# Kernel optimization log

Measured on AMD Instinct MI355X. Metric: run time of the kernel, lower is better.

## Reference

```python
import math
import jax, jax.numpy as jnp
from jax import lax

D_MODEL = 1024
BATCH = 4
SEQ = 4096
DEPTH = 1

MEM_LEN = 256
D_FF = 2752
MLA_HEADS = 4
MLA_Q_RANK = 384
MLA_KV_RANK = 256
MLA_NOPE = 128
MLA_ROPE = 64
MLA_V = 128
MLA_QK = MLA_NOPE + MLA_ROPE
MLA_WIDTH = MLA_HEADS * MLA_V
SSM_WIDTH = D_MODEL - MLA_WIDTH
SSM_GROUP = 16
SSM_GROUPS = SSM_WIDTH // SSM_GROUP
SSM_STATE = 64
DT_MIN = 1e-3
DT_MAX = 1e-1
XATTN_HEADS = 4
XATTN_HEAD_DIM = 128
XATTN_WIDTH = XATTN_HEADS * XATTN_HEAD_DIM
IN_SPLITS = [MLA_Q_RANK, MLA_Q_RANK + MLA_KV_RANK, MLA_Q_RANK + MLA_KV_RANK + MLA_ROPE]
IN_WIDTH = MLA_Q_RANK + MLA_KV_RANK + MLA_ROPE + SSM_WIDTH
Q_BLOCK = 128
ROPE_THETA = 10000.0
EPS = 1e-6


def rms_norm(x, g):
    xf = x.astype(jnp.float32)
    y = xf * lax.rsqrt(jnp.mean(xf * xf, axis=-1, keepdims=True) + EPS)
    return (y * g.astype(jnp.float32)).astype(x.dtype)


def swiglu(h, w_gate, w_up, w_down):
    return (jax.nn.silu(h @ w_gate) * (h @ w_up)) @ w_down


def rope(x, pos):
    half = x.shape[-1] // 2
    inv = ROPE_THETA ** (-jnp.arange(half, dtype=jnp.float32) / half)
    ang = (pos.astype(jnp.float32)[..., None] * inv)[:, :, None, :]
    cos, sin = jnp.cos(ang), jnp.sin(ang)
    x1 = x[..., :half].astype(jnp.float32)
    x2 = x[..., half:].astype(jnp.float32)
    return jnp.concatenate([x1 * cos - x2 * sin, x2 * cos + x1 * sin], axis=-1).astype(x.dtype)


def causal_block_attention(q, k, v):
    B, S, H, Dk = q.shape
    Dv = v.shape[-1]
    nb = S // Q_BLOCK
    scale = Dk ** -0.5
    qb = q.reshape(B, nb, Q_BLOCK, H, Dk).transpose(1, 0, 2, 3, 4)
    kpos = jnp.arange(S)

    def one_block(args):
        q_blk, i = args
        s = jnp.einsum('bqhd,bkhd->bhqk', q_blk, k).astype(jnp.float32) * scale
        qpos = i * Q_BLOCK + jnp.arange(Q_BLOCK)
        s = jnp.where(qpos[:, None] >= kpos[None, :], s, -jnp.inf)
        p = jax.nn.softmax(s, axis=-1).astype(v.dtype)
        return jnp.einsum('bhqk,bkhd->bqhd', p, v)

    out = lax.map(one_block, (qb, jnp.arange(nb)))
    return out.transpose(1, 0, 2, 3, 4).reshape(B, S, H, Dv)


def mla_mixer(c_q_in, c_kv_in, k_r, pos, q_norm, w_uq, kv_norm, w_ukv, qk_norm_q, qk_norm_k):
    B, S, _ = c_q_in.shape
    c_q = rms_norm(c_q_in, q_norm)
    q = (c_q @ w_uq).reshape(B, S, MLA_HEADS, MLA_QK)
    c_kv = rms_norm(c_kv_in, kv_norm)
    kv = (c_kv @ w_ukv).reshape(B, S, MLA_HEADS, MLA_NOPE + MLA_V)
    k_nope, v = kv[..., :MLA_NOPE], kv[..., MLA_NOPE:]
    k_rope = jnp.broadcast_to(k_r[:, :, None, :], (B, S, MLA_HEADS, MLA_ROPE))
    k = jnp.concatenate([k_nope, k_rope], axis=-1)
    q = rms_norm(q, qk_norm_q)
    k = rms_norm(k, qk_norm_k)
    q = jnp.concatenate([q[..., :MLA_NOPE], rope(q[..., MLA_NOPE:], pos)], axis=-1)
    k = jnp.concatenate([k[..., :MLA_NOPE], rope(k[..., MLA_NOPE:], pos)], axis=-1)
    o = causal_block_attention(q, k, v)
    return o.reshape(B, S, MLA_WIDTH)


def _complex_linear_combine(e1, e2):
    a1r, a1i, b1r, b1i = e1
    a2r, a2i, b2r, b2i = e2
    ar = a2r * a1r - a2i * a1i
    ai = a2r * a1i + a2i * a1r
    br = a2r * b1r - a2i * b1i + b2r
    bi = a2r * b1i + a2i * b1r + b2i
    return (ar, ai, br, bi)


def s5_mixer(u, a_re, a_im, log_dt, b_re, b_im, c_re, c_im, d, w_glu, b_glu):
    B, S, _ = u.shape
    f32 = jnp.float32
    uf = u.astype(f32).reshape(B, S, SSM_GROUPS, SSM_GROUP)
    lr, li = a_re.astype(f32), a_im.astype(f32)
    dt = jnp.exp(log_dt.astype(f32))[:, None]
    decay = jnp.exp(lr * dt)
    ar = decay * jnp.cos(li * dt)
    ai = decay * jnp.sin(li * dt)
    den = lr * lr + li * li
    nr = ar - 1.0
    coef_r = (nr * lr + ai * li) / den
    coef_i = (ai * lr - nr * li) / den
    br, bi = b_re.astype(f32), b_im.astype(f32)
    bbar_r = coef_r[..., None] * br - coef_i[..., None] * bi
    bbar_i = coef_r[..., None] * bi + coef_i[..., None] * br
    bu_r = jnp.einsum('bsgh,gph->bsgp', uf, bbar_r)
    bu_i = jnp.einsum('bsgh,gph->bsgp', uf, bbar_i)
    ar_t = jnp.broadcast_to(ar, bu_r.shape)
    ai_t = jnp.broadcast_to(ai, bu_r.shape)
    _, _, xr, xi = lax.associative_scan(_complex_linear_combine, (ar_t, ai_t, bu_r, bu_i), axis=1)
    y = (jnp.einsum('bsgp,ghp->bsgh', xr, c_re.astype(f32))
         - jnp.einsum('bsgp,ghp->bsgh', xi, c_im.astype(f32))
         + d.astype(f32) * uf)
    y = y.reshape(B, S, SSM_WIDTH)
    g = jax.nn.gelu(y)
    out = g * jax.nn.sigmoid(g @ w_glu.astype(f32) + b_glu.astype(f32))
    return out.astype(u.dtype)


def memory_cross_attention(h, mem, mem_norm, w_q, w_kv, qn, kn, w_o):
    B, S, _ = h.shape
    M = mem.shape[1]
    q = (h @ w_q).reshape(B, S, XATTN_HEADS, XATTN_HEAD_DIM)
    m = rms_norm(mem, mem_norm)
    kv = (m @ w_kv).reshape(B, M, 2, XATTN_HEADS, XATTN_HEAD_DIM)
    k, v = kv[:, :, 0], kv[:, :, 1]
    q = rms_norm(q, qn)
    k = rms_norm(k, kn)
    s = jnp.einsum('bshd,bmhd->bhsm', q, k).astype(jnp.float32) * (XATTN_HEAD_DIM ** -0.5)
    p = jax.nn.softmax(s, axis=-1).astype(v.dtype)
    o = jnp.einsum('bhsm,bmhd->bshd', p, v).reshape(B, S, XATTN_WIDTH)
    return o @ w_o


def setup_inputs(seed: int = 0) -> dict:
    key = jax.random.key(seed)
    ks = iter(jax.random.split(key, 48))
    f32 = jnp.float32

    def nrm(shape):
        return jax.random.normal(next(ks), (DEPTH,) + shape, f32)

    def w(shape, fan_in):
        return nrm(shape) * (fan_in ** -0.5)

    def gain(dim):
        return 1.0 + 0.02 * nrm((dim,))

    x = jax.random.normal(next(ks), (BATCH, SEQ, D_MODEL), f32)
    mem = jax.random.normal(next(ks), (BATCH, MEM_LEN, D_MODEL), f32)
    positions = (jax.random.randint(next(ks), (BATCH, 1), 0, 1024, jnp.int32)
                 + jnp.arange(SEQ, dtype=jnp.int32)[None, :])
    ffn1_norm = gain(D_MODEL)
    ffn1_w_gate = w((D_MODEL, D_FF), D_MODEL)
    ffn1_w_up = w((D_MODEL, D_FF), D_MODEL)
    ffn1_w_down = w((D_FF, D_MODEL), D_FF)
    mix_norm = gain(D_MODEL)
    w_in = w((D_MODEL, IN_WIDTH), D_MODEL)
    mla_q_norm = gain(MLA_Q_RANK)
    mla_w_uq = w((MLA_Q_RANK, MLA_HEADS * MLA_QK), MLA_Q_RANK)
    mla_kv_norm = gain(MLA_KV_RANK)
    mla_w_ukv = w((MLA_KV_RANK, MLA_HEADS * (MLA_NOPE + MLA_V)), MLA_KV_RANK)
    mla_qk_norm_q = gain(MLA_QK)
    mla_qk_norm_k = gain(MLA_QK)
    n = jnp.arange(SSM_STATE, dtype=f32)
    ssm_a_re = -0.5 + 0.01 * nrm((SSM_GROUPS, SSM_STATE))
    ssm_a_im = math.pi * n + 0.01 * nrm((SSM_GROUPS, SSM_STATE))
    ssm_log_dt = jax.random.uniform(next(ks), (DEPTH, SSM_GROUPS), f32, math.log(DT_MIN), math.log(DT_MAX))
    ssm_b_re = nrm((SSM_GROUPS, SSM_STATE, SSM_GROUP)) * (0.5 / SSM_GROUP) ** 0.5
    ssm_b_im = nrm((SSM_GROUPS, SSM_STATE, SSM_GROUP)) * (0.5 / SSM_GROUP) ** 0.5
    ssm_c_re = nrm((SSM_GROUPS, SSM_GROUP, SSM_STATE)) * (0.5 / SSM_STATE) ** 0.5
    ssm_c_im = nrm((SSM_GROUPS, SSM_GROUP, SSM_STATE)) * (0.5 / SSM_STATE) ** 0.5
    ssm_d = nrm((SSM_GROUPS, SSM_GROUP))
    ssm_w_glu = w((SSM_WIDTH, SSM_WIDTH), SSM_WIDTH)
    ssm_b_glu = 0.01 * nrm((SSM_WIDTH,))
    out_norm_mla = gain(MLA_WIDTH)
    out_norm_ssm = gain(SSM_WIDTH)
    w_o = w((MLA_WIDTH + SSM_WIDTH, D_MODEL), MLA_WIDTH + SSM_WIDTH)
    xattn_norm = gain(D_MODEL)
    mem_norm = gain(D_MODEL)
    xattn_w_q = w((D_MODEL, XATTN_WIDTH), D_MODEL)
    xattn_w_kv = w((D_MODEL, 2 * XATTN_WIDTH), D_MODEL)
    xattn_q_norm = gain(XATTN_HEAD_DIM)
    xattn_k_norm = gain(XATTN_HEAD_DIM)
    xattn_w_o = w((XATTN_WIDTH, D_MODEL), XATTN_WIDTH)
    ffn2_norm = gain(D_MODEL)
    ffn2_w_gate = w((D_MODEL, D_FF), D_MODEL)
    ffn2_w_up = w((D_MODEL, D_FF), D_MODEL)
    ffn2_w_down = w((D_FF, D_MODEL), D_FF)
    return {
        'x': x, 'mem': mem, 'positions': positions,
        'ffn1_norm': ffn1_norm, 'ffn1_w_gate': ffn1_w_gate, 'ffn1_w_up': ffn1_w_up, 'ffn1_w_down': ffn1_w_down,
        'mix_norm': mix_norm, 'w_in': w_in,
        'mla_q_norm': mla_q_norm, 'mla_w_uq': mla_w_uq, 'mla_kv_norm': mla_kv_norm, 'mla_w_ukv': mla_w_ukv,
        'mla_qk_norm_q': mla_qk_norm_q, 'mla_qk_norm_k': mla_qk_norm_k,
        'ssm_a_re': ssm_a_re, 'ssm_a_im': ssm_a_im, 'ssm_log_dt': ssm_log_dt,
        'ssm_b_re': ssm_b_re, 'ssm_b_im': ssm_b_im, 'ssm_c_re': ssm_c_re, 'ssm_c_im': ssm_c_im,
        'ssm_d': ssm_d, 'ssm_w_glu': ssm_w_glu, 'ssm_b_glu': ssm_b_glu,
        'out_norm_mla': out_norm_mla, 'out_norm_ssm': out_norm_ssm, 'w_o': w_o,
        'xattn_norm': xattn_norm, 'mem_norm': mem_norm, 'xattn_w_q': xattn_w_q, 'xattn_w_kv': xattn_w_kv,
        'xattn_q_norm': xattn_q_norm, 'xattn_k_norm': xattn_k_norm, 'xattn_w_o': xattn_w_o,
        'ffn2_norm': ffn2_norm, 'ffn2_w_gate': ffn2_w_gate, 'ffn2_w_up': ffn2_w_up, 'ffn2_w_down': ffn2_w_down,
    }


def reference(x, mem, positions,
              ffn1_norm, ffn1_w_gate, ffn1_w_up, ffn1_w_down,
              mix_norm, w_in,
              mla_q_norm, mla_w_uq, mla_kv_norm, mla_w_ukv, mla_qk_norm_q, mla_qk_norm_k,
              ssm_a_re, ssm_a_im, ssm_log_dt, ssm_b_re, ssm_b_im, ssm_c_re, ssm_c_im,
              ssm_d, ssm_w_glu, ssm_b_glu,
              out_norm_mla, out_norm_ssm, w_o,
              xattn_norm, mem_norm, xattn_w_q, xattn_w_kv, xattn_q_norm, xattn_k_norm, xattn_w_o,
              ffn2_norm, ffn2_w_gate, ffn2_w_up, ffn2_w_down):
    for l in range(DEPTH):
        x = x + 0.5 * swiglu(rms_norm(x, ffn1_norm[l]), ffn1_w_gate[l], ffn1_w_up[l], ffn1_w_down[l])
        h = rms_norm(x, mix_norm[l])
        proj = h @ w_in[l]
        c_q_in, c_kv_in, k_r, u = jnp.split(proj, IN_SPLITS, axis=-1)
        y_mla = mla_mixer(c_q_in, c_kv_in, k_r, positions, mla_q_norm[l], mla_w_uq[l],
                          mla_kv_norm[l], mla_w_ukv[l], mla_qk_norm_q[l], mla_qk_norm_k[l])
        y_ssm = s5_mixer(u, ssm_a_re[l], ssm_a_im[l], ssm_log_dt[l], ssm_b_re[l], ssm_b_im[l],
                         ssm_c_re[l], ssm_c_im[l], ssm_d[l], ssm_w_glu[l], ssm_b_glu[l])
        y = jnp.concatenate([rms_norm(y_mla, out_norm_mla[l]), rms_norm(y_ssm, out_norm_ssm[l])], axis=-1)
        x = x + y @ w_o[l]
# ... rest of the reference not shown
```

## Files before the change

### kernel.hip

```cpp
#include <hip/hip_runtime.h>
#include <cstdint>
#include <cstdio>

typedef unsigned short bf16_t;
typedef short bf16x8 __attribute__((ext_vector_type(8)));
typedef short bf16x4 __attribute__((ext_vector_type(4)));
typedef float f32x4 __attribute__((ext_vector_type(4)));
typedef float f32x16 __attribute__((ext_vector_type(16)));
typedef unsigned u32x2 __attribute__((ext_vector_type(2)));
typedef unsigned u32x4 __attribute__((ext_vector_type(4)));

constexpr int BATCH = 4, SEQ = 4096, DM = 1024, T = BATCH * SEQ, MEML = 256, TM = BATCH * MEML;
constexpr int DFF = 2752, DFFP = 2816, NUP = 2 * DFFP;
constexpr int NIN = 1280;
constexpr int PQ = 0, PKR = 384, PKV = 512, PU = 768;
constexpr int QRANK = 384, KVRANK = 256, NH = 4, DQK = 192, DNOPE = 128, DROPE = 64, DV = 128;
constexpr int SSMW = 512, SG = 32, SP = 64;
constexpr float EPS = 1e-6f;
constexpr float LOG2E = 1.4426950408889634f;
constexpr float QSCALE = 0.07216878364870322f * LOG2E;
constexpr float XSCALE = 0.08838834764831845f * LOG2E;

constexpr size_t MiB = 1u << 20;
constexpr size_t WS_CTL = 0;
// ... 84 lines not shown
        case 4: return WDesc{FI(8), nullptr, 1216, DM, WB(WS_WINT), NIN, DM, FI(7), FI(7), DM, 2, 1216, 0};
        case 5: return WDesc{FI(10), nullptr, 768, QRANK, WB(WS_WUQT), 1024, QRANK, FI(9), FI(9), QRANK, 3, 768, 0};
        case 6: return WDesc{FI(12), nullptr, 1024, KVRANK, WB(WS_WUKVT), 1024, KVRANK, FI(11), FI(11), KVRANK, 0, 1024, 0};
        case 7: return WDesc{FI(23), nullptr, 512, 512, WB(WS_WGLUT), 512, 512, nullptr, nullptr, 0, 0, 512, 0};
        case 8: return WDesc{FI(27), nullptr, DM, DM, WB(WS_WOT), DM, DM, FI(25), FI(26), 512, 0, DM, 0};
        case 9: return WDesc{FI(30), nullptr, 512, DM, WB(WS_WXQT), 512, DM, FI(28), FI(28), DM, 0, 512, 0};
        case 10: return WDesc{FI(31), nullptr, DM, DM, WB(WS_WXKVT), DM, DM, FI(29), FI(29), DM, 0, DM, 0};
        default: return WDesc{FI(34), nullptr, DM, 512, WB(WS_WXOT), DM, 512, nullptr, nullptr, 0, 0, DM, 0};
    }
#undef FI
#undef WB
}
__device__ __forceinline__ int wmat_tiles(int m) {
    switch (m) { case 0: case 1: return (NUP / 64) * (DM / 64); case 2: case 3: return (DM / 64) * (DFFP / 64); case 4: return (NIN / 64) * (DM / 64); case 5: return 16 * (QRANK / 64);
        case 6: return 16 * (KVRANK / 64); case 7: return 64; case 8: return 256; case 9: return 8 * 16; case 10: return 256; default: return 16 * 8; }
}
constexpr int WTILES_TOTAL = 2 * (NUP / 64) * (DM / 64) + 2 * (DM / 64) * (DFFP / 64) + (NIN / 64) * (DM / 64) + 16 * (QRANK / 64) + 16 * (KVRANK / 64) + 64 + 256 + 128 + 256 + 128;
__device__ __forceinline__ void convert_tile_load(const WDesc& d, int nc, int kc, int vtid, float* tile, int& valid) {
    const float* src0; const float* src1; const int c0 = src_chunk_col(d, 2 * nc, src0), c1 = src_chunk_col(d, 2 * nc + 1, src1); const int k0 = 64 * kc;
    valid = (k0 < d.Ksrc) ? ((c0 >= 0 ? 1 : 0) | (c1 >= 0 ? 2 : 0)) : 0;
    if (valid) {
        for (int e = vtid; e < 64 * 64; e += 256) { const int kk = e >> 6, nn = e & 63; const int k = k0 + kk; const int sub = nn >> 5; const int cc = sub ? c1 : c0; const float* src = sub ? src1 : src0;
            float gg = 1.f; if (d.g) gg = (k < d.gsplit) ? d.g[k] : d.g2[k - d.gsplit];
            tile[kk * 65 + nn] = (cc >= 0) ? src[(size_t)k * d.ldw + cc + (nn & 31)] * gg : 0.f; }
    }
}
__device__ __forceinline__ void convert_tile_store(const WDesc& d, int nc, int kc, int vtid, const float* tile, int valid) {
    const int k0 = 64 * kc;
    for (int e = vtid; e < 64 * 8; e += 256) { const int nn = e >> 3, ch = e & 7;
        u32x4 o = {0u, 0u, 0u, 0u};
        if (valid) { o.x = pk2(tile[(8 * ch + 0) * 65 + nn], tile[(8 * ch + 1) * 65 + nn]); o.y = pk2(tile[(8 * ch + 2) * 65 + nn], tile[(8 * ch + 3) * 65 + nn]);
                     o.z = pk2(tile[(8 * ch + 4) * 65 + nn], tile[(8 * ch + 5) * 65 + nn]); o.w = pk2(tile[(8 * ch + 6) * 65 + nn], tile[(8 * ch + 7) * 65 + nn]); }
        *(u32x4*)(d.dst + (size_t)(64 * nc + nn) * d.K + k0 + 8 * ch) = o; }
}
__device__ __forceinline__ void convert_item_wave(const WDesc& d, int nc, int kc, int lane, LAS float* scr) {
    const float* src; const int col0 = src_chunk_col(d, nc, src); const int k0 = 64 * kc, n0 = 32 * nc; const int c = lane & 7;
    if (col0 < 0 || k0 >= d.Ksrc) {
#pragma unroll
        for (int j = 0; j < 4; ++j) { const int n = (lane >> 3) + 8 * j; *(u32x4*)(d.dst + (size_t)(n0 + n) * d.K + k0 + 8 * c) = (u32x4){0u, 0u, 0u, 0u}; }
        return; }
    const float* sp = src + (size_t)(k0 + (lane >> 3)) * d.ldw + col0 + 4 * c;
    f32x4 v[8]; float gg[8];
#pragma unroll
    for (int i = 0; i < 8; ++i) { v[i] = *(const f32x4*)(sp + (size_t)(8 * i) * d.ldw); const int k = k0 + (lane >> 3) + 8 * i; gg[i] = d.g ? ((k < d.gsplit) ? d.g[k] : d.g2[k - d.gsplit]) : 1.f; }
#pragma unroll
    for (int i = 0; i < 8; ++i) { LAS float* w = scr + ((lane >> 3) + 8 * i) * 33 + 4 * c; w[0] = v[i][0] * gg[i]; w[1] = v[i][1] * gg[i]; w[2] = v[i][2] * gg[i]; w[3] = v[i][3] * gg[i]; }
    asm volatile("s_waitcnt lgkmcnt(0)" ::: "memory");
#pragma unroll
    for (int j = 0; j < 4; ++j) { const int n = (lane >> 3) + 8 * j; const LAS float* s = scr + (8 * c) * 33 + n;
        u32x4 o; o.x = pk2(s[0 * 33], s[1 * 33]); o.y = pk2(s[2 * 33], s[3 * 33]); o.z = pk2(s[4 * 33], s[5 * 33]); o.w = pk2(s[6 * 33], s[7 * 33]);
        *(u32x4*)(d.dst + (size_t)(n0 + n) * d.K + k0 + 8 * c) = o; }
    asm volatile("s_waitcnt lgkmcnt(0)" ::: "memory");
}
constexpr int NCONV_ITEMS = 2 * WTILES_TOTAL, NROW_ITEMS = T / 8, NMEM_ITEMS = TM / 8, NROPE_ITEMS = T * 32 / 512, NP0_ITEMS = NCONV_ITEMS + NROW_ITEMS + NMEM_ITEMS + NROPE_ITEMS;
constexpr int CW_Q0 = 64;
__device__ __forceinline__ void row_to_bf16(const float* x, bf16_t* out, float* ss4, int row, int lane) {
    const f32x4* xr = (const f32x4*)(x + (size_t)row * DM) + lane; float s = 0.f;
    unsigned long long* o8 = (unsigned long long*)(out + (size_t)row * DM) + lane;
#pragma unroll
    for (int j = 0; j < 4; ++j) { const f32x4 v = xr[64 * j]; s += dot4(v); o8[64 * j] = (unsigned long long)pk2(v[0], v[1]) | ((unsigned long long)pk2(v[2], v[3]) << 32); }
    s = wave_sum(s);
    if (lane < 4) ss4[row * 4 + lane] = lane == 0 ? s : 0.f;
}
__device__ __forceinline__ void rope_entry(const int* pos, float2* tab, int idx) {
    const int t = idx >> 5, i = idx & 31;
    const double inv = exp2(-(double)i / 32.0 * 13.287712379549449);
    double a = (double)pos[t] * inv; a -= 6.283185307179586 * rint(a / 6.283185307179586);
    float s, c; sincosf((float)a, &s, &c); tab[idx] = make_float2(c, s);
}

__device__ __forceinline__ float rs_from4(const float* ss4, int row, float invc) { const f32x4 s = *(const f32x4*)(ss4 + 4 * row); return rsqrtf(((s[0] + s[1]) + (s[2] + s[3])) * invc + EPS); }

namespace pg8 {
#define PG8_LAS __attribute__((address_space(3)))
constexpr int BM = 256, BK = 64, HALF = 128, HTB = HALF * BK * 2, STAGE_BYTES = 8 * HTB, NXCD = 8, WGM = 8;
__host__ __device__ __forceinline__ int lds_byte(int r, int c) { const int st = (r >> 4) * 2 + (c >> 5), rr = r & 15, cc = c & 31, ob = rr * 64 + cc * 2; return st * 1024 + (ob ^ (((ob >> 9) & 1) << 5)); }
__host__ __device__ __forceinline__ void stage_rc(int b, int& R, int& C) { const int st = b / 1024, sb = b % 1024, swz = sb ^ (((sb >> 9) & 1) << 5); R = (st >> 1) * 16 + swz / 64; C = (st & 1) * 32 + (swz % 64) / 2; }
__host__ __device__ __forceinline__ int perm32(int rho) { const int n = rho >> 4, i = rho & 15; return 8 * (i >> 2) + 4 * n + (i & 3); }
struct Unit { int pm, pn; };
struct Gemm { const bf16_t* A; const bf16_t* Bt; int lda; int K; int M, N; };
struct StaticOrder {
    int nM, nN, nwg, G, c;
    __device__ void init(int M, int N, int G_, int c_) { nM = M / BM; nN = N / BM; nwg = nM * nN; G = G_; c = c_; }
    __device__ bool next(int i, Unit& u) const {
        const long L = (long)i * G + c; if (c < 0 || L >= nwg) return false;
        int wgid = (int)L; { const int q = nwg / NXCD, r = nwg % NXCD, xcd = wgid % NXCD, off = wgid / NXCD; wgid = (xcd < r ? xcd * (q + 1) : r * (q + 1) + (xcd - r) * q) + off; }
        const int nig = WGM * nN, gid = wgid / nig, fm = gid * WGM, gsz = (nM - fm) < WGM ? (nM - fm) : WGM;
        u.pm = fm + ((wgid % nig) % gsz); u.pn = (wgid % nig) / gsz; return true;
    }
};
template <class Epi>
__device__ __forceinline__ void gemm_phase(int tid, PG8_LAS unsigned char* lds, PG8_LAS float* scr, const Gemm g, const StaticOrder& S, const Epi& E) {
    const int wid = __builtin_amdgcn_readfirstlane(tid >> 6), lane = tid & 63, wr = wid >> 2, wc = wid & 3, fr = lane & 15, fq = lane >> 4;
    const int K = g.K, nt = K / BK;
    unsigned voffA[2], voffB[2];
#pragma unroll
    for (int i = 0; i < 2; ++i) { int R, C; stage_rc(tid * 16 + i * 8192, R, C); const int Rb = Epi::PERM ? ((R & ~31) + perm32(R & 31)) : R;
        voffA[i] = (unsigned)(R * g.lda + C) * 2u; voffB[i] = (unsigned)(Rb * K + C) * 2u; }
    const size_t kstep = (size_t)(BK * 2);
    const size_t hstepA = (size_t)HALF * g.lda * 2, hstepB = (size_t)HALF * K * 2;
    const size_t tstepA = 2 * hstepA, tstepB = 2 * hstepB;
    const unsigned ldsw = (unsigned)wid * 1024u;
    const int aoff = lds_byte(wr * 64 + fr, fq * 8), boff = lds_byte(wc * 32 + fr, fq * 8);
#define PG8_SA(b, h) (((b) * 2 + (h)) * HTB)
#define PG8_SB(b, h) ((4 + (b) * 2 + (h)) * HTB)
#define PG8_STAGE(bufoff, gbase, voff) do { _Pragma("unroll") for (int _i = 0; _i < 2; ++_i) \
        __builtin_amdgcn_global_load_lds((const unsigned*)((const char*)(gbase) + (voff)[_i]), (PG8_LAS unsigned*)(lds + (bufoff) + ldsw + _i * 8192), 16, 0, 0); } while (0)
// ... 479 lines not shown
__device__ __forceinline__ void pow_entry(float lr, float li, double dt, int n, float& re, float& im) {
    double a = (double)li * dt * (double)n; a -= 6.283185307179586 * rint(a * 0.15915494309189535); float sn, cs; __sincosf((float)a, &sn, &cs); const float mag = __expf((float)((double)lr * dt * (double)n)); re = mag * cs; im = mag * sn;
}
__device__ __forceinline__ void ssm_tables_item(int item, int tid, unsigned char* ldsb, unsigned char* ws) {
    const int g = item >> 3, part = item & 7;
    float2* pw = (float2*)ldsb;
    float2* bb = pw + 64 * 33;
    float2* cc = bb + 64 * 16;
    const float* a_re = EFI(15); const float* a_im = EFI(16); const float* log_dt = EFI(17);
    const double dt = exp((double)log_dt[g]);
    for (int e = tid; e < 64 * 33; e += NTHREADS_C) { const int p = e / 33, n = e % 33; float re, im; pow_entry(a_re[g * SP + p], a_im[g * SP + p], dt, n, re, im); pw[e] = make_float2(re, im); }
    { const float* b_re = EFI(18); const float* b_im = EFI(19);
      for (int e = tid; e < 64 * 16; e += NTHREADS_C) { const int p = e >> 4, h = e & 15; const float lr = a_re[g * SP + p], li = a_im[g * SP + p];
        float ar, ai; pow_entry(lr, li, dt, 1, ar, ai); const float den = lr * lr + li * li, nr = ar - 1.f;
        const float cr = (nr * lr + ai * li) / den, ci = (ai * lr - nr * li) / den; const float br = b_re[(g * SP + p) * 16 + h], bi = b_im[(g * SP + p) * 16 + h];
        bb[e] = make_float2(cr * br - ci * bi, cr * bi + ci * br); } }
    { const float* c_re = EFI(20); const float* c_im = EFI(21);
      for (int e = tid; e < 16 * 64; e += NTHREADS_C) cc[e] = make_float2(c_re[g * 16 * SP + e], c_im[g * 16 * SP + e]); }
    __syncthreads();
    if (part < 4) {
        const int hh = tid & 255, h = hh >> 4, h2 = hh & 15, tau0 = 8 * part + 4 * (tid >> 8);
        float acc[4];
#pragma unroll
        for (int j = 0; j < 4; ++j) acc[j] = 0.f;
        for (int p = 0; p < 64; ++p) { const float2 b = bb[p * 16 + h2], cv = cc[h * 64 + p];
#pragma unroll
            for (int j = 0; j < 4; ++j) { const float2 w = pw[p * 33 + tau0 + j]; const float wr = w.x * b.x - w.y * b.y, wi = w.x * b.y + w.y * b.x; acc[j] += cv.x * wr - cv.y * wi; } }
        if (tau0 == 0 && h == h2) acc[0] += EFI(22)[g * 16 + h];
        bf16_t* KT = EB16(WS_KT) + (size_t)g * 8192;
#pragma unroll
        for (int j = 0; j < 4; ++j) KT[((tau0 + j) * 16 + h) * 16 + h2] = (bf16_t)f2bf(acc[j]);
    } else if (part < 6) {
        bf16_t* BsT = EB16(WS_BST) + (size_t)g * 65536; const int k = tid, s = k >> 4, h2 = k & 15;
        for (int n = 64 * (part - 4); n < 64 * (part - 3); ++n) { const int p = n & 63; const float2 w = pw[p * 33 + 31 - s], b = bb[p * 16 + h2];
            const float v = (n < 64) ? (w.x * b.x - w.y * b.y) : (w.x * b.y + w.y * b.x); BsT[n * 512 + k] = (bf16_t)f2bf(v); }
    } else {
        bf16_t* CmT = EB16(WS_CMT) + (size_t)g * 65536; const int k = tid & 127, p = k & 63;
        for (int j = 0; j < 64; ++j) { const int n = 256 * (part - 6) + (tid >> 7) + 4 * j, t = n >> 4, h = n & 15; const float2 w = pw[p * 33 + t + 1], cv = cc[h * 64 + p];
            const float v = (k < 64) ? (cv.x * w.x - cv.y * w.y) : -(cv.x * w.y + cv.y * w.x); CmT[n * 128 + k] = (bf16_t)f2bf(v); }
    }
    __syncthreads();
}
__device__ __forceinline__ float gelu_tanh(float y) { const float z = 0.7978845608028654f * (y + 0.044715f * y * y * y); return y / (1.f + __expf(-2.f * z)); }
__device__ __forceinline__ void ssm_unit(int bg, int tid, LAS unsigned char* L, unsigned char* ws) {
    const int b = bg >> 5, g = bg & 31, lane = tid & 63, wid = __builtin_amdgcn_readfirstlane(tid >> 6), fr = lane & 15, fq = lane >> 4;
    const bf16_t* U = EB16(WS_U) + (size_t)b * SEQ * SSMW + g * 16;
    const bf16_t* BsT = EB16(WS_BST) + (size_t)g * 65536; const bf16_t* CmT = EB16(WS_CMT) + (size_t)g * 65536;
    bf16_t* Gout = EB16(WS_G) + (size_t)b * SEQ * SSMW + g * 16;
    { const u32x4* src = (const u32x4*)(EB16(WS_KT) + (size_t)g * 8192); LAS u32x4* dst = (LAS u32x4*)(L + SSM_KTL); dst[tid] = src[tid]; dst[tid + NTHREADS_C] = src[tid + NTHREADS_C]; }
    float xr = 0.f, xi = 0.f, Ar = 0.f, Ai = 0.f;
    if (wid == 0) pow_entry(EFI(15)[g * SP + lane], EFI(16)[g * SP + lane], exp((double)EFI(17)[g]), 32, Ar, Ai);
    const int tl0 = wid, tl1 = 15 - wid, tl2 = 16 + wid, tl3 = 31 - wid;
#define SSM_T(tt) ((tt) == 0 ? tl0 : (tt) == 1 ? tl1 : (tt) == 2 ? tl2 : tl3)
#pragma unroll 1
    for (int hf = 0; hf < 2; ++hf) {
#pragma unroll
        for (int i = 0; i < 4; ++i) { const int row = tid + NTHREADS_C * i; const u32x4* s = (const u32x4*)(U + (size_t)(hf * 2048 + row) * SSMW); LAS unsigned char* d = L + SSM_UL + (row >> 5) * SSM_UL_STRIDE + (row & 31) * 32;
            const u32x4 v0 = s[0], v1 = s[1]; *(LAS u32x4*)d = v0; *(LAS u32x4*)(d + 16) = v1; }
        __syncthreads();
        { f32x4 sacc[4];
#pragma unroll
          for (int mf = 0; mf < 4; ++mf) sacc[mf] = (f32x4){0.f, 0.f, 0.f, 0.f};
#pragma unroll 1
          for (int ks = 0; ks < 16; ++ks) { const bf16x8 bfr = *(const bf16x8*)(BsT + (size_t)(16 * wid + fr) * 512 + 32 * ks + 8 * fq);
#pragma unroll
              for (int mf = 0; mf < 4; ++mf) { const bf16x8 afr = *(const LAS bf16x8*)(L + SSM_UL + (16 * mf + fr) * SSM_UL_STRIDE + (2 * ks + (fq >> 1)) * 32 + (fq & 1) * 16);
                  sacc[mf] = __builtin_amdgcn_mfma_f32_16x16x32_bf16(bfr, afr, sacc[mf], 0, 0, 0); } }
#pragma unroll
          for (int mf = 0; mf < 4; ++mf) *(LAS f32x4*)(L + SSM_SL + ((16 * mf + fr) * 128 + 16 * wid + 4 * fq) * 4) = sacc[mf]; }
        __syncthreads();
        if (wid == 0) { const LAS float* S = (const LAS float*)(L + SSM_SL);
#pragma unroll 2
            for (int c = 0; c < 64; ++c) { LAS bf16_t* xp = (LAS bf16_t*)(L + SSM_XPL + c * SSM_XP_STRIDE); xp[lane] = (bf16_t)f2bf(xr); xp[64 + lane] = (bf16_t)f2bf(xi);
                const float sr = S[c * 128 + lane], si = S[c * 128 + 64 + lane]; const float nr = Ar * xr - Ai * xi + sr, ni = Ar * xi + Ai * xr + si; xr = nr; xi = ni; } }
        f32x4 acc[4][4];
#pragma unroll
        for (int tt = 0; tt < 4; ++tt)
#pragma unroll
            for (int mf = 0; mf < 4; ++mf) acc[tt][mf] = (f32x4){0.f, 0.f, 0.f, 0.f};
#pragma unroll 1
        for (int ks = 0; ks < 16; ++ks) { if (2 * ks > tl3) break;
            bf16x8 afr[4];
#pragma unroll
            for (int mf = 0; mf < 4; ++mf) afr[mf] = *(const LAS bf16x8*)(L + SSM_UL + (16 * mf + fr) * SSM_UL_STRIDE + (2 * ks + (fq >> 1)) * 32 + (fq & 1) * 16);
#pragma unroll
            for (int tt = 0; tt < 4; ++tt) { const int t = SSM_T(tt);
                if (2 * ks <= t) { const int tau = t - 2 * ks - (fq >> 1); bf16x8 bfr = {0, 0, 0, 0, 0, 0, 0, 0};
                    if (tau >= 0) bfr = *(const LAS bf16x8*)(L + SSM_KTL + ((tau * 16 + fr) * 16 + 8 * (fq & 1)) * 2);
#pragma unroll
                    for (int mf = 0; mf < 4; ++mf) acc[tt][mf] = __builtin_amdgcn_mfma_f32_16x16x32_bf16(bfr, afr[mf], acc[tt][mf], 0, 0, 0); } } }
        __syncthreads();
#pragma unroll 1
        for (int ks = 0; ks < 4; ++ks) { bf16x8 afr[4];
#pragma unroll
            for (int mf = 0; mf < 4; ++mf) afr[mf] = *(const LAS bf16x8*)(L + SSM_XPL + (16 * mf + fr) * SSM_XP_STRIDE + (32 * ks + 8 * fq) * 2);
#pragma unroll
            for (int tt = 0; tt < 4; ++tt) { const int t = SSM_T(tt); const bf16x8 bfr = *(const bf16x8*)(CmT + (size_t)(t * 16 + fr) * 128 + 32 * ks + 8 * fq);
#pragma unroll
                for (int mf = 0; mf < 4; ++mf) acc[tt][mf] = __builtin_amdgcn_mfma_f32_16x16x32_bf16(bfr, afr[mf], acc[tt][mf], 0, 0, 0); } }
#pragma unroll
        for (int tt = 0; tt < 4; ++tt) { const int t = SSM_T(tt);
#pragma unroll
            for (int mf = 0; mf < 4; ++mf) { f32x4 v = acc[tt][mf];
#pragma unroll
                for (int i = 0; i < 4; ++i) v[i] = gelu_tanh(v[i]);
                st_bf4(Gout + (size_t)(hf * 2048 + (16 * mf + fr) * 32 + t) * SSMW + 4 * fq, v); } }
        __syncthreads();
    }
#undef SSM_T
}

constexpr int NWAVES = 8, NTHREADS = NWAVES * 64;
constexpr int RING_BYTES = 131072, LDSCTL_OFF = RING_BYTES, MISC_OFF = LDSCTL_OFF + 320, SCR_OFF = RING_BYTES + 1024, LDS_BYTES = 163840;
constexpr size_t CTL_ZERO_BYTES = 64 * 1024;
constexpr int CW_BAR = 1024;
#define RLX_AGENT __ATOMIC_RELAXED, __HIP_MEMORY_SCOPE_AGENT
#define XB_TMO      128
#define XB_XCNT(j)  (256  + 64 * (j))
#define XB_XSUB(j)  (1280 + 64 * (j))
#define XB_XGEN(j)  (2304 + 64 * (j))
#define XB_TOP      3328
#define XB_TOPGEN   3392
#define XCD_BAR_WORDS 3456
#define XB_SPIN_CAP (1u << 24)
static_assert((CW_BAR + XCD_BAR_WORDS) * 4 <= (int)CTL_ZERO_BYTES, "barrier words inside the memset region");
__device__ __forceinline__ unsigned xb_ld(unsigned* p)              { return __hip_atomic_load(p, __ATOMIC_RELAXED, __HIP_MEMORY_SCOPE_AGENT); }
__device__ __forceinline__ unsigned xb_add(unsigned* p, unsigned v) { return __hip_atomic_fetch_add(p, v, __ATOMIC_RELAXED, __HIP_MEMORY_SCOPE_AGENT); }
__device__ __forceinline__ unsigned xb_xcc_id() { return (unsigned)__builtin_amdgcn_s_getreg((3 << 11) | 20) & 0xFu; }
#define XB_SPIN(cond, bar) do { unsigned _sp = 0; while (cond) { __builtin_amdgcn_s_sleep(1); \
    if ((++_sp & 255u) == 0u) { if (xb_ld(&(bar)[XB_TMO])) break; if (_sp > XB_SPIN_CAP) { atomicAdd(&(bar)[XB_TMO], 1u); break; } } } } while (0)
struct XcdBarrier { unsigned* bar; unsigned x; volatile LAS unsigned* st; };
__device__ __forceinline__ XcdBarrier xcd_barrier_post(unsigned* bar, volatile LAS unsigned* st) {
    XcdBarrier b; b.bar = bar; b.x = xb_xcc_id(); b.st = st;
    if (threadIdx.x == 0) (void)xb_add(&bar[XB_XCNT(b.x)], 1u);
    return b;
}
__device__ __forceinline__ void xcd_barrier_complete(unsigned* bar, unsigned x, unsigned& nloc, unsigned& nx) {
    const unsigned G = gridDim.x * gridDim.y * gridDim.z;
    unsigned sum, cnt, mine, sp = 0u;
    for (;;) {
        sum = 0u; cnt = 0u; mine = 0u;
#pragma unroll
        for (unsigned j = 0; j < 16; ++j) { const unsigned c = xb_ld(&bar[XB_XCNT(j)]); sum += c; cnt += (c > 0u) ? 1u : 0u; mine = (j == x) ? c : mine; }
        if (sum == G) break;
        __builtin_amdgcn_s_sleep(1);
        if ((++sp & 255u) == 0u) { if (xb_ld(&bar[XB_TMO])) break; if (sp > XB_SPIN_CAP) { atomicAdd(&bar[XB_TMO], 1u); break; } }
    }
    nloc = mine > 0u ? mine : 1u; nx = cnt > 0u ? cnt : 1u;
}
__device__ __forceinline__ void xcd_barrier(const XcdBarrier& b) {
    asm volatile("s_waitcnt vmcnt(0)" ::: "memory");
    __syncthreads();
    if (threadIdx.x == 0) {
        unsigned* bar = b.bar;
        __builtin_amdgcn_s_waitcnt(0);
        unsigned nloc = b.st[0], nx = b.st[1];
        if (nloc == 0u) { xcd_barrier_complete(bar, b.x, nloc, nx); b.st[0] = nloc; b.st[1] = nx; }
        const unsigned old = xb_add(&bar[XB_XSUB(b.x)], 1u);
        const unsigned gen = old / nloc;
        if (old + 1u == (gen + 1u) * nloc) {
            __builtin_amdgcn_fence(__ATOMIC_RELEASE, "agent");
            asm volatile("s_waitcnt vmcnt(0)" ::: "memory");
            const unsigned og = xb_add(&bar[XB_TOP], 1u);
            const unsigned tg = og / nx;
            if (og + 1u == (tg + 1u) * nx) xb_add(&bar[XB_TOPGEN], 1u);
            else XB_SPIN(xb_ld(&bar[XB_TOPGEN]) == tg, bar);
            __builtin_amdgcn_fence(__ATOMIC_ACQUIRE, "agent");
            xb_add(&bar[XB_XGEN(b.x)], 1u);
            asm volatile("s_waitcnt vmcnt(0)" ::: "memory");
        } else {
            XB_SPIN(xb_ld(&bar[XB_XGEN(b.x)]) == gen, bar);
            __builtin_amdgcn_fence(__ATOMIC_ACQUIRE, "agent");
            asm volatile("s_waitcnt vmcnt(0)" ::: "memory");
        }
    }
    __syncthreads();
}

constexpr int REP5A = 1, REP5S = 1; constexpr int REP0 = 1; constexpr int REP1 = 1; constexpr int REP2 = 1; constexpr int REP3 = 1; constexpr int REP4 = 1; constexpr int REP5 = 1; constexpr int REP6 = 1; constexpr int REP7 = 1; constexpr int REP8 = 1; constexpr int REP9 = 1; constexpr int REP10 = 1; constexpr int REP11 = 1;
#define FI(i) ((const float*)karg(i))
#define KOUT() ((float*)karg(39))
#define KWS() ((unsigned char*)karg(40))
#define B16(off) ((bf16_t*)(ws + (off)))
#define F32(off) ((float*)(ws + (off)))
#define PHASE_IDS() int tid = threadIdx.x; asm volatile("" : "+v"(tid)); const int lane = tid & 63, wave = __builtin_amdgcn_readfirstlane(tid >> 6), half = tid >> 8, vtid = tid & 255; \
    const int G = gridDim.x, bid = blockIdx.x; unsigned char* ws = KWS(); (void)lane; (void)wave; (void)half; (void)vtid; (void)G; (void)bid; (void)ws
#define FOR_VB(vb, n) for (int vb = 2 * bid + half; vb < (n); vb += 2 * G)
#define RING ((LAS unsigned char*)lds)
#define SCR ((LAS float*)(lds + SCR_OFF))
__global__ void __launch_bounds__(NTHREADS, 2) fwd_megakernel(Params P) {
    extern __shared__ __attribute__((aligned(16))) unsigned char lds[];
    { const int tid0 = threadIdx.x; for (int u = tid0; u < (LDS_BYTES - LDSCTL_OFF) / 4; u += NTHREADS) ((unsigned*)(lds + LDSCTL_OFF))[u] = 0u; }
    __syncthreads();
    XcdBarrier bar = xcd_barrier_post((unsigned*)(KWS() + WS_CTL) + CW_BAR, (volatile LAS unsigned*)(lds + MISC_OFF) + 8);
#define GRID_BAR() xcd_barrier(bar)

#pragma unroll 1
    for (int rep = 0; rep < REP0; ++rep) {
    { PHASE_IDS();
        for (int it = bid; it < 8 * SG; it += G) ssm_tables_item(it, tid, lds, ws);
        LAS float* scr = (LAS float*)(lds + wave * 8448);
        for (int idx = bid * NWAVES + wave; idx < NP0_ITEMS; idx += G * NWAVES) {
            if (idx < NCONV_ITEMS) { int r = idx, m = 0; for (; m < NWMAT - 1; ++m) { const int nt = 2 * wmat_tiles(m); if (r < nt) break; r -= nt; }
                const WDesc d = get_wdesc(ws, m); const int nch = d.N / 32; convert_item_wave(d, r % nch, r / nch, lane, scr); }
            else if (idx < NCONV_ITEMS + NROW_ITEMS) { const int r0 = 8 * (idx - NCONV_ITEMS); const float* x = FI(0);
#pragma unroll 2
                for (int j = 0; j < 8; ++j) row_to_bf16(x, B16(WS_XB), F32(WS_SS), r0 + j, lane); }
            else if (idx < NCONV_ITEMS + NROW_ITEMS + NMEM_ITEMS) { const int r0 = 8 * (idx - NCONV_ITEMS - NROW_ITEMS); const float* mem = FI(1);
                for (int j = 0; j < 8; ++j) row_to_bf16(mem, B16(WS_MEMB), F32(WS_SSMEM), r0 + j, lane); }
            else { const int e0 = 512 * (idx - NCONV_ITEMS - NROW_ITEMS - NMEM_ITEMS); const int* pos = (const int*)karg(2);
                for (int j = 0; j < 8; ++j) rope_entry(pos, (float2*)(ws + WS_ROPE), e0 + 64 * j + lane); }
        }
    }
    GRID_BAR(); }
#pragma unroll 1
    for (int rep = 0; rep < REP1; ++rep) {
    { PHASE_IDS(); pg8::Gemm g{B16(WS_XB), B16(WS_W1T), DM, DM, T, NUP}; pg8::StaticOrder S; S.init(T, NUP, G, bid);
      const PEpiUp<1> e{0, ws}; pg8::gemm_phase(tid, RING, SCR, g, S, e); }
    GRID_BAR(); }
#pragma unroll 1
    for (int rep = 0; rep < REP2; ++rep) {
    { PHASE_IDS(); pg8::Gemm g{B16(WS_H), B16(WS_WD1T), DFFP, DFFP, T, DM}; pg8::StaticOrder S; S.init(T, DM, G, bid);
      const PEpiRes<0> e{0, ws}; pg8::gemm_phase(tid, RING, SCR, g, S, e); }
    GRID_BAR(); }
#pragma unroll 1
    for (int rep = 0; rep < REP3; ++rep) {
    { PHASE_IDS(); pg8::Gemm g{B16(WS_XB), B16(WS_WINT), DM, DM, T, NIN}; pg8::StaticOrder S; S.init(T, NIN, G, bid);
      const PEpiIn e{0, ws}; pg8::gemm_phase(tid, RING, SCR, g, S, e); }
    { PHASE_IDS(); pg8::Gemm g{B16(WS_MEMB), B16(WS_WXKVT), DM, DM, TM, DM}; pg8::StaticOrder S; S.init(TM, DM, G, (bid >= 64 && bid < 80) ? bid - 64 : -1); S.G = 16;
      const PEpiMemKV<false> e{0, ws}; pg8::gemm_phase(tid, RING, SCR, g, S, e); }
    GRID_BAR(); }
#pragma unroll 1
    for (int rep = 0; rep < REP4; ++rep) {
    { PHASE_IDS(); pg8::Gemm g{B16(WS_CQ), B16(WS_WUQT), QRANK, QRANK, T, 1024}; pg8::StaticOrder S; S.init(T, 1024, G, bid);
      const PEpiQ e{0, ws}; pg8::gemm_phase(tid, RING, SCR, g, S, e); }
    { PHASE_IDS(); pg8::Gemm g{B16(WS_CKV), B16(WS_WUKVT), KVRANK, KVRANK, T, 1024}; pg8::StaticOrder S; S.init(T, 1024, G, bid);
      const PEpiKV<false> e{0, ws}; pg8::gemm_phase(tid, RING, SCR, g, S, e); }
    GRID_BAR(); }
#pragma unroll 1
    for (int rep = 0; rep < REP5; ++rep) {
    { PHASE_IDS(); const int vcu = (G % 8 == 0) ? (bid % 8) * (G / 8) + bid / 8 : bid;
#pragma unroll 1
      for (int rr = 0; rr < REP5A; ++rr)
      for (int v = vcu; v < 256; v += G) { const int bh = v >> 4, j = v & 15, b = bh / NH, h = bh % NH;
          const int wq = wave >> 1, qblk = (wq == 0) ? j : (wq == 1) ? 31 - j : (wq == 2) ? 63 - j : 32 + j;
          att::attn_wg<DQK, true>(tid, RING, B16(WS_Q) + (size_t)b * SEQ * (NH * DQK) + DQK * h, NH * DQK, B16(WS_K) + (size_t)b * SEQ * (NH * DQK) + DQK * h, NH * DQK, B16(WS_V) + (size_t)b * SEQ * 512 + DV * h, 512,
                                  B16(WS_YCAT) + (size_t)b * SEQ * DM + DV * h, DM, F32(WS_SSY) + (size_t)b * SEQ * 8 + h, 8, 64 * qblk + 32 * (wave & 1), qblk + 1, 64 - j); } }
    { PHASE_IDS(); const int vcu = (G % 8 == 0) ? (bid % 8) * (G / 8) + bid / 8 : bid;
#pragma unroll 1
      for (int rr = 0; rr < REP5S; ++rr)
      for (int v = vcu; v < 256; v += G) if ((v & 15) >= 8) ssm_unit((v >> 4) * 8 + (v & 15) - 8, tid, RING, ws); }
    GRID_BAR(); }
#pragma unroll 1
    for (int rep = 0; rep < REP6; ++rep) {
    { PHASE_IDS(); pg8::Gemm g{B16(WS_G), B16(WS_WGLUT), SSMW, SSMW, T, SSMW}; pg8::StaticOrder S; S.init(T, SSMW, G, bid);
      const PEpiGlu e{0, ws}; pg8::gemm_phase(tid, RING, SCR, g, S, e); }
    GRID_BAR(); }
#pragma unroll 1
    for (int rep = 0; rep < REP7; ++rep) {
    { PHASE_IDS(); pg8::Gemm g{B16(WS_YCAT), B16(WS_WOT), DM, DM, T, DM}; pg8::StaticOrder S; S.init(T, DM, G, bid);
      const PEpiWo e{8, ws}; pg8::gemm_phase(tid, RING, SCR, g, S, e); }
    GRID_BAR(); }
#pragma unroll 1
    for (int rep = 0; rep < REP8; ++rep) {
    { PHASE_IDS(); pg8::Gemm g{B16(WS_XB), B16(WS_WXQT), DM, DM, T, 512}; pg8::StaticOrder S; S.init(T, 512, G, bid);
      const PEpiXQ e{0, ws}; pg8::gemm_phase(tid, RING, SCR, g, S, e); }
    GRID_BAR(); }
#pragma unroll 1
    for (int rep = 0; rep < REP9; ++rep) {
    { PHASE_IDS(); const int vcu = (G % 8 == 0) ? (bid % 8) * (G / 8) + bid / 8 : bid;
      for (int v = vcu; v < 256; v += G) { const int bh = v >> 4, qb = v & 15, b = bh / NH, h = bh % NH; const size_t row0 = (size_t)b * SEQ + 256 * qb;
        att::attn_wg<128, false>(tid, RING, B16(WS_XQ) + (size_t)b * SEQ * 512 + 128 * h, 512, B16(WS_XK) + (size_t)b * MEML * 512 + 128 * h, 512, B16(WS_XV) + (size_t)b * MEML * 512 + 128 * h, 512,
                                 B16(WS_XO) + (size_t)b * SEQ * 512 + 128 * h, 512, (float*)nullptr, 0, 256 * qb + 32 * wave, MEML / 64, MEML / 64); } }
    GRID_BAR(); }
#pragma unroll 1
    for (int rep = 0; rep < REP10; ++rep) {
    { PHASE_IDS(); pg8::Gemm g{B16(WS_XO), B16(WS_WXOT), 512, 512, T, DM}; pg8::StaticOrder S; S.init(T, DM, G, bid);
      const PEpiRes<1> e{0, ws}; pg8::gemm_phase(tid, RING, SCR, g, S, e); }
    GRID_BAR(); }
#pragma unroll 1
    for (int rep = 0; rep < REP11; ++rep) {
    { PHASE_IDS(); pg8::Gemm g{B16(WS_XB), B16(WS_W2T), DM, DM, T, NUP}; pg8::StaticOrder S; S.init(T, NUP, G, bid);
      const PEpiUp<1> e{0, ws}; pg8::gemm_phase(tid, RING, SCR, g, S, e); }
    GRID_BAR(); }
    { PHASE_IDS(); pg8::Gemm g{B16(WS_H), B16(WS_WD2T), DFFP, DFFP, T, DM}; pg8::StaticOrder S; S.init(T, DM, G, bid);
      const PEpiRes<2> e{0, ws}; pg8::gemm_phase(tid, RING, SCR, g, S, e); }
}

extern "C" void kernel_launch(void* const* d_in, const int* in_sizes, int n_in, void* d_out, int out_size, void* d_ws, size_t ws_size, hipStream_t stream) {
    static int grid = 0;
    if (grid == 0) {
        if (n_in != 39 || out_size != T * DM || ws_size < WS_END) { fprintf(stderr, "kernel_launch: unexpected shapes (n_in %d out %d ws %zu)\n", n_in, out_size, ws_size); grid = -1; return; }
        int dev = 0, cus = 0, per_cu = 0;
        if (hipGetDevice(&dev) != hipSuccess || hipDeviceGetAttribute(&cus, hipDeviceAttributeMultiprocessorCount, dev) != hipSuccess) { grid = -1; return; }
        if (hipFuncSetAttribute((const void*)fwd_megakernel, hipFuncAttributeMaxDynamicSharedMemorySize, LDS_BYTES) != hipSuccess) { fprintf(stderr, "kernel_launch: hipFuncSetAttribute failed\n"); grid = -1; return; }
        if (hipOccupancyMaxActiveBlocksPerMultiprocessor(&per_cu, (const void*)fwd_megakernel, NTHREADS, LDS_BYTES) != hipSuccess || per_cu < 1) { fprintf(stderr, "kernel_launch: occupancy query says %d\n", per_cu); }
        (void)hipGetLastError();
        grid = cus;
    }
    if (grid < 0) return;
    (void)hipMemsetAsync((char*)d_ws + WS_CTL, 0, CTL_ZERO_BYTES, stream);
    Params p{};
    for (int i = 0; i < 39; ++i) p.in[i] = d_in[i];
    p.out = (float*)d_out; p.ws = (unsigned char*)d_ws;
    hipLaunchKernelGGL(fwd_megakernel, dim3(grid), dim3(NTHREADS), LDS_BYTES, stream, p);
}
```

Before: 1.103 ms.

## Defer weight conversions and SSM tables into idle blocks of later phases

Weight-matrix bf16 conversion, previously done entirely in phase 0, is split by matrix mask. The matrices not needed early are converted in later phases by blocks left idle by smaller GEMMs, and SSM table construction moves to blocks idle during the memory-KV GEMM phase. The aim is to shorten the serial phase-0 prologue by overlapping this work with under-occupied GEMM phases. Separately, the SSM unit preloads its B and C weight fragments into registers and unrolls the chunk loops, batching LDS reads in the scan. This raises register pressure and relies on the conversion ordering matching when each weight is first used.

```diff
diff --git a/kernel.hip b/kernel.hip
--- a/kernel.hip
+++ b/kernel.hip
@@ -160,7 +160,15 @@
         *(u32x4*)(d.dst + (size_t)(n0 + n) * d.K + k0 + 8 * c) = o; }
     asm volatile("s_waitcnt lgkmcnt(0)" ::: "memory");
 }
-constexpr int NCONV_ITEMS = 2 * WTILES_TOTAL, NROW_ITEMS = T / 8, NMEM_ITEMS = TM / 8, NROPE_ITEMS = T * 32 / 512, NP0_ITEMS = NCONV_ITEMS + NROW_ITEMS + NMEM_ITEMS + NROPE_ITEMS;
+__device__ __forceinline__ void convert_subset(unsigned mask, int wrank, int nwaves, int lane, LAS float* scr, unsigned char* ws) {
+    for (int m = 0; m < NWMAT; ++m) { if (!((mask >> m) & 1u)) continue;
+        const WDesc d = get_wdesc(ws, m); const int nt = 2 * wmat_tiles(m), nch = d.N / 32;
+        for (int r = wrank; r < nt; r += nwaves) convert_item_wave(d, r % nch, r / nch, lane, scr); }
+}
+constexpr unsigned WM_P0 = (1u << 0) | (1u << 2) | (1u << 4) | (1u << 5) | (1u << 6) | (1u << 7) | (1u << 10);
+constexpr unsigned WM_P6 = (1u << 1) | (1u << 8) | (1u << 9);
+constexpr unsigned WM_P8 = (1u << 3) | (1u << 11);
+constexpr int NCONV_ITEMS = 2 * WTILES_TOTAL, NROW_ITEMS = T / 8, NMEM_ITEMS = TM / 8, NROPE_ITEMS = T * 32 / 512, NP0_ITEMS = NROW_ITEMS + NMEM_ITEMS + NROPE_ITEMS;
 constexpr int CW_Q0 = 64;
 __device__ __forceinline__ void row_to_bf16(const float* x, bf16_t* out, float* ss4, int row, int lane) {
     const f32x4* xr = (const f32x4*)(x + (size_t)row * DM) + lane; float s = 0.f;
@@ -746,33 +754,44 @@
     if (wid == 0) pow_entry(EFI(15)[g * SP + lane], EFI(16)[g * SP + lane], exp((double)EFI(17)[g]), 32, Ar, Ai);
     const int tl0 = wid, tl1 = 15 - wid, tl2 = 16 + wid, tl3 = 31 - wid;
 #define SSM_T(tt) ((tt) == 0 ? tl0 : (tt) == 1 ? tl1 : (tt) == 2 ? tl2 : tl3)
+    bf16x8 cfr[4][4];
+#pragma unroll
+    for (int ks = 0; ks < 4; ++ks)
+#pragma unroll
+        for (int tt = 0; tt < 4; ++tt) cfr[ks][tt] = *(const bf16x8*)(CmT + (size_t)(SSM_T(tt) * 16 + fr) * 128 + 32 * ks + 8 * fq);
 #pragma unroll 1
     for (int hf = 0; hf < 2; ++hf) {
 #pragma unroll
         for (int i = 0; i < 4; ++i) { const int row = tid + NTHREADS_C * i; const u32x4* s = (const u32x4*)(U + (size_t)(hf * 2048 + row) * SSMW); LAS unsigned char* d = L + SSM_UL + (row >> 5) * SSM_UL_STRIDE + (row & 31) * 32;
             const u32x4 v0 = s[0], v1 = s[1]; *(LAS u32x4*)d = v0; *(LAS u32x4*)(d + 16) = v1; }
         __syncthreads();
-        { f32x4 sacc[4];
+        { f32x4 sacc[4]; bf16x8 bfr[16];
+#pragma unroll
+          for (int ks = 0; ks < 16; ++ks) bfr[ks] = *(const bf16x8*)(BsT + (size_t)(16 * wid + fr) * 512 + 32 * ks + 8 * fq);
 #pragma unroll
           for (int mf = 0; mf < 4; ++mf) sacc[mf] = (f32x4){0.f, 0.f, 0.f, 0.f};
-#pragma unroll 1
-          for (int ks = 0; ks < 16; ++ks) { const bf16x8 bfr = *(const bf16x8*)(BsT + (size_t)(16 * wid + fr) * 512 + 32 * ks + 8 * fq);
+#pragma unroll
+          for (int ks = 0; ks < 16; ++ks) {
 #pragma unroll
               for (int mf = 0; mf < 4; ++mf) { const bf16x8 afr = *(const LAS bf16x8*)(L + SSM_UL + (16 * mf + fr) * SSM_UL_STRIDE + (2 * ks + (fq >> 1)) * 32 + (fq & 1) * 16);
-                  sacc[mf] = __builtin_amdgcn_mfma_f32_16x16x32_bf16(bfr, afr, sacc[mf], 0, 0, 0); } }
+                  sacc[mf] = __builtin_amdgcn_mfma_f32_16x16x32_bf16(bfr[ks], afr, sacc[mf], 0, 0, 0); } }
 #pragma unroll
           for (int mf = 0; mf < 4; ++mf) *(LAS f32x4*)(L + SSM_SL + ((16 * mf + fr) * 128 + 16 * wid + 4 * fq) * 4) = sacc[mf]; }
         __syncthreads();
         if (wid == 0) { const LAS float* S = (const LAS float*)(L + SSM_SL);
+#pragma unroll 1
+            for (int c0 = 0; c0 < 64; c0 += 8) { float sr[8], si[8];
+#pragma unroll
+                for (int i = 0; i < 8; ++i) { sr[i] = S[(c0 + i) * 128 + lane]; si[i] = S[(c0 + i) * 128 + 64 + lane]; }
+#pragma unroll
+                for (int i = 0; i < 8; ++i) { LAS bf16_t* xp = (LAS bf16_t*)(L + SSM_XPL + (c0 + i) * SSM_XP_STRIDE); xp[lane] = (bf16_t)f2bf(xr); xp[64 + lane] = (bf16_t)f2bf(xi);
+                    const float nr = Ar * xr - Ai * xi + sr[i], ni = Ar * xi + Ai * xr + si[i]; xr = nr; xi = ni; } } }
+        f32x4 acc[4][4];
+#pragma unroll
+        for (int tt = 0; tt < 4; ++tt)
+#pragma unroll
+            for (int mf = 0; mf < 4; ++mf) acc[tt][mf] = (f32x4){0.f, 0.f, 0.f, 0.f};
 #pragma unroll 2
-            for (int c = 0; c < 64; ++c) { LAS bf16_t* xp = (LAS bf16_t*)(L + SSM_XPL + c * SSM_XP_STRIDE); xp[lane] = (bf16_t)f2bf(xr); xp[64 + lane] = (bf16_t)f2bf(xi);
-                const float sr = S[c * 128 + lane], si = S[c * 128 + 64 + lane]; const float nr = Ar * xr - Ai * xi + sr, ni = Ar * xi + Ai * xr + si; xr = nr; xi = ni; } }
-        f32x4 acc[4][4];
-#pragma unroll
-        for (int tt = 0; tt < 4; ++tt)
-#pragma unroll
-            for (int mf = 0; mf < 4; ++mf) acc[tt][mf] = (f32x4){0.f, 0.f, 0.f, 0.f};
-#pragma unroll 1
         for (int ks = 0; ks < 16; ++ks) { if (2 * ks > tl3) break;
             bf16x8 afr[4];
 #pragma unroll
@@ -784,14 +803,14 @@
 #pragma unroll
                     for (int mf = 0; mf < 4; ++mf) acc[tt][mf] = __builtin_amdgcn_mfma_f32_16x16x32_bf16(bfr, afr[mf], acc[tt][mf], 0, 0, 0); } } }
         __syncthreads();
-#pragma unroll 1
+#pragma unroll
         for (int ks = 0; ks < 4; ++ks) { bf16x8 afr[4];
 #pragma unroll
             for (int mf = 0; mf < 4; ++mf) afr[mf] = *(const LAS bf16x8*)(L + SSM_XPL + (16 * mf + fr) * SSM_XP_STRIDE + (32 * ks + 8 * fq) * 2);
 #pragma unroll
-            for (int tt = 0; tt < 4; ++tt) { const int t = SSM_T(tt); const bf16x8 bfr = *(const bf16x8*)(CmT + (size_t)(t * 16 + fr) * 128 + 32 * ks + 8 * fq);
-#pragma unroll
-                for (int mf = 0; mf < 4; ++mf) acc[tt][mf] = __builtin_amdgcn_mfma_f32_16x16x32_bf16(bfr, afr[mf], acc[tt][mf], 0, 0, 0); } }
+            for (int tt = 0; tt < 4; ++tt) {
+#pragma unroll
+                for (int mf = 0; mf < 4; ++mf) acc[tt][mf] = __builtin_amdgcn_mfma_f32_16x16x32_bf16(cfr[ks][tt], afr[mf], acc[tt][mf], 0, 0, 0); } }
 #pragma unroll
         for (int tt = 0; tt < 4; ++tt) { const int t = SSM_T(tt);
 #pragma unroll
@@ -892,17 +911,15 @@
 #pragma unroll 1
     for (int rep = 0; rep < REP0; ++rep) {
     { PHASE_IDS();
-        for (int it = bid; it < 8 * SG; it += G) ssm_tables_item(it, tid, lds, ws);
         LAS float* scr = (LAS float*)(lds + wave * 8448);
+        convert_subset(WM_P0, bid * NWAVES + wave, G * NWAVES, lane, scr, ws);
         for (int idx = bid * NWAVES + wave; idx < NP0_ITEMS; idx += G * NWAVES) {
-            if (idx < NCONV_ITEMS) { int r = idx, m = 0; for (; m < NWMAT - 1; ++m) { const int nt = 2 * wmat_tiles(m); if (r < nt) break; r -= nt; }
-                const WDesc d = get_wdesc(ws, m); const int nch = d.N / 32; convert_item_wave(d, r % nch, r / nch, lane, scr); }
-            else if (idx < NCONV_ITEMS + NROW_ITEMS) { const int r0 = 8 * (idx - NCONV_ITEMS); const float* x = FI(0);
+            if (idx < NROW_ITEMS) { const int r0 = 8 * idx; const float* x = FI(0);
 #pragma unroll 2
                 for (int j = 0; j < 8; ++j) row_to_bf16(x, B16(WS_XB), F32(WS_SS), r0 + j, lane); }
-            else if (idx < NCONV_ITEMS + NROW_ITEMS + NMEM_ITEMS) { const int r0 = 8 * (idx - NCONV_ITEMS - NROW_ITEMS); const float* mem = FI(1);
+            else if (idx < NROW_ITEMS + NMEM_ITEMS) { const int r0 = 8 * (idx - NROW_ITEMS); const float* mem = FI(1);
                 for (int j = 0; j < 8; ++j) row_to_bf16(mem, B16(WS_MEMB), F32(WS_SSMEM), r0 + j, lane); }
-            else { const int e0 = 512 * (idx - NCONV_ITEMS - NROW_ITEMS - NMEM_ITEMS); const int* pos = (const int*)karg(2);
+            else { const int e0 = 512 * (idx - NROW_ITEMS - NMEM_ITEMS); const int* pos = (const int*)karg(2);
                 for (int j = 0; j < 8; ++j) rope_entry(pos, (float2*)(ws + WS_ROPE), e0 + 64 * j + lane); }
         }
     }
@@ -923,6 +940,8 @@
       const PEpiIn e{0, ws}; pg8::gemm_phase(tid, RING, SCR, g, S, e); }
     { PHASE_IDS(); pg8::Gemm g{B16(WS_MEMB), B16(WS_WXKVT), DM, DM, TM, DM}; pg8::StaticOrder S; S.init(TM, DM, G, (bid >= 64 && bid < 80) ? bid - 64 : -1); S.G = 16;
       const PEpiMemKV<false> e{0, ws}; pg8::gemm_phase(tid, RING, SCR, g, S, e); }
+    { PHASE_IDS(); if (G > 80 && bid >= 80) for (int it = bid - 80; it < 8 * SG; it += G - 80) ssm_tables_item(it, tid, lds, ws);
+      if (G <= 80) for (int it = bid; it < 8 * SG; it += G) ssm_tables_item(it, tid, lds, ws); }
     GRID_BAR(); }
 #pragma unroll 1
     for (int rep = 0; rep < REP4; ++rep) {
@@ -949,6 +968,9 @@
     for (int rep = 0; rep < REP6; ++rep) {
     { PHASE_IDS(); pg8::Gemm g{B16(WS_G), B16(WS_WGLUT), SSMW, SSMW, T, SSMW}; pg8::StaticOrder S; S.init(T, SSMW, G, bid);
       const PEpiGlu e{0, ws}; pg8::gemm_phase(tid, RING, SCR, g, S, e); }
+    { PHASE_IDS(); const int nun = (T / 256) * (SSMW / 256);
+      if (G > nun) { if (bid >= nun) convert_subset(WM_P6, (bid - nun) * NWAVES + wave, (G - nun) * NWAVES, lane, (LAS float*)(lds + wave * 8448), ws); }
+      else convert_subset(WM_P6, bid * NWAVES + wave, G * NWAVES, lane, (LAS float*)(lds + wave * 8448), ws); }
     GRID_BAR(); }
 #pragma unroll 1
     for (int rep = 0; rep < REP7; ++rep) {
@@ -959,6 +981,9 @@
     for (int rep = 0; rep < REP8; ++rep) {
     { PHASE_IDS(); pg8::Gemm g{B16(WS_XB), B16(WS_WXQT), DM, DM, T, 512}; pg8::StaticOrder S; S.init(T, 512, G, bid);
       const PEpiXQ e{0, ws}; pg8::gemm_phase(tid, RING, SCR, g, S, e); }
+    { PHASE_IDS(); const int nun = (T / 256) * (512 / 256);
+      if (G > nun) { if (bid >= nun) convert_subset(WM_P8, (bid - nun) * NWAVES + wave, (G - nun) * NWAVES, lane, (LAS float*)(lds + wave * 8448), ws); }
+      else convert_subset(WM_P8, bid * NWAVES + wave, G * NWAVES, lane, (LAS float*)(lds + wave * 8448), ws); }
     GRID_BAR(); }
 #pragma unroll 1
     for (int rep = 0; rep < REP9; ++rep) {
```

Result: faster. 1.066 ms (-3.3%).
